# Kernel optimization log

Hardware: AMD Instinct MI355X
Metric: run time of the kernel (lower is better)

The kernel has to match this reference:

```python
"""Two layers of a hybrid decoder trunk with parallel head groups (Hymba-style).

Each layer is one conditioned mixer sub-layer with sandwich RMSNorm:
  (shift, scale, gate) = silu(c) @ W_ada + b_ada                       c: (BATCH, D_MODEL)
  h = RMSNorm_pre(x) * (1 + scale) + shift                             x: (BATCH, SEQ, D_MODEL)
  [x_rnn | g_rnn | x_pool | g_pool] = h @ W_in                         single combined input projection
  y_rnn  = RG-LRU(causal depthwise conv4(x_rnn)) * silu(g_rnn)         8 heads x 128
  y_pool = LayerScale(blockdiag(trailing multi-scale mean(x_pool) - x_pool)) * silu(g_pool)
                                                                       4 groups x 256, windows 2/4/8/16
  y = concat(y_rnn, y_pool) @ W_out                                    single output projection
  x = x + gate * RMSNorm_post(y)
All mixing is causal. Output: (BATCH, SEQ, D_MODEL).
"""
import jax
import jax.numpy as jnp
from jax import lax

D_MODEL = 1024
BATCH = 8
SEQ = 4096
DEPTH = 2

D_RNN = D_MODEL
D_POOL = D_MODEL
D_MIX = D_RNN + D_POOL
N_RNN_HEADS = 8
RNN_HEAD_DIM = D_RNN // N_RNN_HEADS
CONV_WIDTH = 4
LRU_C = 8.0
POOL_WINDOWS = (2, 4, 8, 16)
N_POOL_GROUPS = len(POOL_WINDOWS)
POOL_GROUP_DIM = D_POOL // N_POOL_GROUPS
NORM_EPS = 1e-6


def rmsnorm(x, g):
    xf = x.astype(jnp.float32)
    y = xf * lax.rsqrt(jnp.mean(xf * xf, axis=-1, keepdims=True) + NORM_EPS)
    return (y * g.astype(jnp.float32)).astype(x.dtype)


def causal_depthwise_conv(x, w, b):
    y = lax.conv_general_dilated(
        x, w[:, None, :].astype(x.dtype), window_strides=(1,),
        padding=[(CONV_WIDTH - 1, 0)],
        dimension_numbers=("NWC", "WIO", "NWC"),
        feature_group_count=x.shape[-1])
    return y + b


def rg_lru(x, w_a, b_a, w_x, b_x, lam):
    B, S, _ = x.shape
    xh = x.reshape(B, S, N_RNN_HEADS, RNN_HEAD_DIM)
    r = jax.nn.sigmoid(jnp.einsum("bshi,hij->bshj", xh, w_a) + b_a).reshape(B, S, D_RNN)
    i = jax.nn.sigmoid(jnp.einsum("bshi,hij->bshj", xh, w_x) + b_x).reshape(B, S, D_RNN)
    log_a = -LRU_C * r.astype(jnp.float32) * jax.nn.softplus(-lam.astype(jnp.float32))
    a = jnp.exp(log_a)
    mult = jnp.sqrt(-jnp.expm1(2.0 * log_a))
    u = mult * (i * x).astype(jnp.float32)

    def step(h, inp):
        a_t, u_t = inp
        h = a_t * h + u_t
        return h, h

    h0 = jnp.zeros((B, D_RNN), jnp.float32)
    _, hs = lax.scan(step, h0, (jnp.swapaxes(a, 0, 1), jnp.swapaxes(u, 0, 1)))
    return jnp.swapaxes(hs, 0, 1).astype(x.dtype)


def multi_scale_pool(x, w, b, scale):
    B, S, _ = x.shape
    xg = x.reshape(B, S, N_POOL_GROUPS, POOL_GROUP_DIM).astype(jnp.float32)
    cs = jnp.cumsum(xg, axis=1)
    t = jnp.arange(S)
    means = []
    for g, win in enumerate(POOL_WINDOWS):
        csg = cs[:, :, g]
        lagged = jnp.pad(csg, ((0, 0), (win, 0), (0, 0)))[:, :S]
        count = jnp.minimum(t + 1, win).astype(jnp.float32)[None, :, None]
        means.append((csg - lagged) / count)
    pooled = (jnp.stack(means, axis=2) - xg).astype(x.dtype)
    y = jnp.einsum("bsgi,gij->bsgj", pooled, w) + b
    return y.reshape(B, S, D_POOL) * scale


def setup_inputs(seed: int = 0) -> dict:
    key = jax.random.key(seed)
    ks = jax.random.split(key, 24)
    f32 = jnp.float32
    nrm = lambda k, shape, s: jax.random.normal(k, shape, f32) * s
    L = DEPTH
    x = jax.random.normal(ks[0], (BATCH, SEQ, D_MODEL), f32)
    c = jax.random.normal(ks[1], (BATCH, D_MODEL), f32)
    ada_w = nrm(ks[2], (L, D_MODEL, 3 * D_MODEL), 0.5 * D_MODEL ** -0.5)
    ada_b = nrm(ks[3], (L, 3 * D_MODEL), 0.01)
    pre_norm_g = 1.0 + nrm(ks[4], (L, D_MODEL), 0.05)
    w_in = nrm(ks[5], (L, D_MODEL, 2 * D_MIX), D_MODEL ** -0.5)
    conv_w = nrm(ks[6], (L, CONV_WIDTH, D_RNN), CONV_WIDTH ** -0.5)
    conv_b = nrm(ks[7], (L, D_RNN), 0.01)
    gate_a_w = nrm(ks[8], (L, N_RNN_HEADS, RNN_HEAD_DIM, RNN_HEAD_DIM), RNN_HEAD_DIM ** -0.5)
    gate_a_b = nrm(ks[9], (L, N_RNN_HEADS, RNN_HEAD_DIM), 0.01)
    gate_x_w = nrm(ks[10], (L, N_RNN_HEADS, RNN_HEAD_DIM, RNN_HEAD_DIM), RNN_HEAD_DIM ** -0.5)
    gate_x_b = nrm(ks[11], (L, N_RNN_HEADS, RNN_HEAD_DIM), 0.01)
    a_c = jax.random.uniform(ks[12], (L, D_RNN), f32, 0.9, 0.999)
    a0 = a_c ** (1.0 / LRU_C)
    lru_lambda = jnp.log(a0) - jnp.log1p(-a0)
    pool_w = nrm(ks[13], (L, N_POOL_GROUPS, POOL_GROUP_DIM, POOL_GROUP_DIM), POOL_GROUP_DIM ** -0.5)
    pool_b = nrm(ks[14], (L, N_POOL_GROUPS, POOL_GROUP_DIM), 0.01)
    pool_scale = jax.random.uniform(ks[15], (L, D_POOL), f32, 0.5, 1.5)
    w_out = nrm(ks[16], (L, D_MIX, D_MODEL), D_MIX ** -0.5)
    post_norm_g = 1.0 + nrm(ks[17], (L, D_MODEL), 0.05)
    return {"x": x, "c": c, "ada_w": ada_w, "ada_b": ada_b, "pre_norm_g": pre_norm_g,
            "w_in": w_in, "conv_w": conv_w, "conv_b": conv_b,
            "gate_a_w": gate_a_w, "gate_a_b": gate_a_b, "gate_x_w": gate_x_w, "gate_x_b": gate_x_b,
            "lru_lambda": lru_lambda, "pool_w": pool_w, "pool_b": pool_b, "pool_scale": pool_scale,
            "w_out": w_out, "post_norm_g": post_norm_g}


def reference(x, c, ada_w, ada_b, pre_norm_g, w_in, conv_w, conv_b,
              gate_a_w, gate_a_b, gate_x_w, gate_x_b, lru_lambda,
              pool_w, pool_b, pool_scale, w_out, post_norm_g):
    c_act = jax.nn.silu(c)
    for l in range(DEPTH):
        mod = c_act @ ada_w[l] + ada_b[l]
        shift, scale, gate = jnp.split(mod, 3, axis=-1)
        h = rmsnorm(x, pre_norm_g[l]) * (1.0 + scale[:, None, :]) + shift[:, None, :]
        proj = h @ w_in[l]
        x_rnn, g_rnn, x_pool, g_pool = jnp.split(
            proj, [D_RNN, 2 * D_RNN, 2 * D_RNN + D_POOL], axis=-1)
        u = causal_depthwise_conv(x_rnn, conv_w[l], conv_b[l])
        y_rnn = rg_lru(u, gate_a_w[l], gate_a_b[l], gate_x_w[l], gate_x_b[l],
                       lru_lambda[l]) * jax.nn.silu(g_rnn)
        y_pool = multi_scale_pool(x_pool, pool_w[l], pool_b[l], pool_scale[l]) * jax.nn.silu(g_pool)
        y = jnp.concatenate([y_rnn, y_pool], axis=-1) @ w_out[l]
        x = x + gate[:, None, :] * rmsnorm(y, post_norm_g[l])
    return x
```

## Files before the change

kernel.hip:

```cpp
#include <hip/hip_runtime.h>
#include <hip/hip_cooperative_groups.h>
#include <cstdio>
#include <cstdint>
namespace cg = cooperative_groups;
__device__ __forceinline__ int opaque_tid() { int t = threadIdx.x; asm volatile("" : "+v"(t)); return t; }
#if defined(__HIP_DEVICE_COMPILE__)
#pragma clang attribute push (__attribute__((target("no-packed-fp32-ops"))), apply_to = function)
#endif
__device__ __forceinline__ float u2f(unsigned x) { return __builtin_bit_cast(float, x); }
__device__ __forceinline__ float i2f(int x) { return __builtin_bit_cast(float, x); }
__device__ __forceinline__ int f2i(float x) { return __builtin_bit_cast(int, x); }
__device__ __forceinline__ int lane_id_() { return (int)__builtin_amdgcn_mbcnt_hi(~0u, __builtin_amdgcn_mbcnt_lo(~0u, 0u)); }
__device__ __forceinline__ float shfl_xor_(float v, int o) { return i2f(__builtin_amdgcn_ds_bpermute((lane_id_() ^ o) << 2, f2i(v))); }
__device__ __forceinline__ float row_last_(float v) { return i2f(__builtin_amdgcn_ds_bpermute((lane_id_() | 15) << 2, f2i(v))); }
__device__ __forceinline__ void sync_threads_() { __builtin_amdgcn_fence(__ATOMIC_RELEASE, "workgroup"); __builtin_amdgcn_s_barrier(); __builtin_amdgcn_fence(__ATOMIC_ACQUIRE, "workgroup"); }
namespace pg8 {
#define PG8_LAS __attribute__((address_space(3)))
typedef unsigned short bf16_t;
typedef short bf16x8 __attribute__((ext_vector_type(8)));
typedef float f32x4 __attribute__((ext_vector_type(4)));
typedef unsigned u32x4 __attribute__((ext_vector_type(4)));
constexpr int BM = 256, BK = 64, HALF = 128, HTB = HALF * BK * 2  , STAGE_BYTES = 8 * HTB, NXCD = 8, WGM = 8;

__host__ __device__ __forceinline__ int lds_byte(int r, int c) { const int st = (r >> 4) * 2 + (c >> 5), rr = r & 15, cc = c & 31, ob = rr * 64 + cc * 2; return st * 1024 + (ob ^ (((ob >> 9) & 1) << 5)); }
// ... 136 lines not shown
            PG8_LDB(B1, 1, 1); PG8_STAGE(PG8_SB(1, 0), b3, voffB);
            PG8_BAR; PG8_WAIT_L(0); PG8_MMA(0, 1, At, B1); PG8_BAR;
            PG8_LDA(At, 1, 1); PG8_STAGE(PG8_SA(1, 0), a3, voffA);
            PG8_BAR; PG8_WAIT_L(0); PG8_MMA(1, 0, At, B0); PG8_BAR; PG8_SCHED;
            PG8_STAGE(PG8_SB(1, 1), b3 + hstep, voffB);
            PG8_WAIT_V(6); PG8_BAR; PG8_MMA(1, 1, At, B1); PG8_BAR;
            }
        }
        if constexpr (ALIGN_EPI) { if (wr == 0) PG8_BAR; }
        if constexpr (!Epi::AFTER_DRAIN) { E(acc, cur, wr, wc, fr, fq); S.done(cur); }
        if (!has_next) break;
#pragma unroll
        for (int a = 0; a < 2; ++a)
#pragma unroll
            for (int b = 0; b < 2; ++b)
#pragma unroll
                for (int m = 0; m < 4; ++m)
#pragma unroll
                    for (int n = 0; n < 2; ++n) acc[a][b][m][n] = (f32x4){0.f, 0.f, 0.f, 0.f};
        cur = nxt; cA = nA; cB = nB; ++ui;
        if constexpr (ALIGN_EPI) { if (wr == 1) PG8_BAR; }
    }
    PG8_WAIT_V(0);
    if constexpr (!ALIGN_EPI) { if (wr == 0) PG8_BAR; }
    PG8_BAR;
    if constexpr (Epi::AFTER_DRAIN) { E.fused(acc, cur, wr, wc, fr, fq, lds, wid, lane); S.done(cur); }
#undef PG8_SA
#undef PG8_SB
#undef PG8_STAGE
#undef PG8_LDA
#undef PG8_LDB
#undef PG8_MMA
#undef PG8_WAIT_V
#undef PG8_WAIT_L
#undef PG8_BAR
#undef PG8_SCHED
}
}
#ifndef PG8_SP2
#define PG8_SP2 true
#endif
#ifndef PG8_ALIGN
#define PG8_ALIGN true
#endif
#ifndef MK_N_LAUNCHES
#define MK_N_LAUNCHES 1
#endif

constexpr int NB = 8, SEQ = 4096, D = 1024, T = NB * SEQ, NPROJ = 4096, DMIX = 2048;
constexpr int NPH = 10;
constexpr float EPS = 1e-6f;
constexpr size_t MiB = 1u << 20;
constexpr size_t WS_WIN = 0, WS_WOUT = 16 * MiB, WS_GW = 24 * MiB, WS_PW = 25 * MiB, WS_MOD = 26 * MiB;
constexpr size_t WS_H = 32 * MiB, WS_YCAT = 96 * MiB, WS_PROJ = 224 * MiB, WS_Y = WS_PROJ, WS_U = WS_H, WS_END = 480 * MiB;
constexpr size_t WS_CTL = 28 * MiB, CTL_BYTES = 16384;
constexpr int LDS_BYTES = 147456, LDS_BST_OFF = 131072 + 64;

#define LAS __attribute__((address_space(3)))
typedef unsigned short bf16;
typedef float f32x4 __attribute__((ext_vector_type(4)));
typedef float f32x2 __attribute__((ext_vector_type(2)));
typedef unsigned u32x4 __attribute__((ext_vector_type(4)));
typedef unsigned u32x2 __attribute__((ext_vector_type(2)));
typedef short bf16x8 __attribute__((ext_vector_type(8)));

struct Args { const float* in[18]; float* out; unsigned char* ws; int ph_lo, ph_hi; };

__device__ __forceinline__ unsigned pk2(float lo, float hi) { return pg8::cvt_pk_bf16(lo, hi); }
__device__ __forceinline__ float bflo(unsigned w) { return u2f(w << 16); }
__device__ __forceinline__ float bfhi(unsigned w) { return u2f(w & 0xffff0000u); }
__device__ __forceinline__ float wave_sum(float v) {
#pragma unroll
    for (int o = 1; o < 64; o <<= 1) v += shfl_xor_(v, o);
    return v;
}
__device__ __forceinline__ float sigmoidf_(float x) { return 1.0f / (1.0f + __expf(-x)); }
__device__ __forceinline__ float siluf_(float x) { return x / (1.0f + __expf(-x)); }

__device__ __forceinline__ void transpose_tile(const float* W, int K, int N, bf16* WT, LAS float* scr, int k0, int n0, int drow, int lane) {
    {
        f32x4 v[8];
#pragma unroll
        for (int i = 0; i < 8; ++i) v[i] = *(const f32x4*)(W + (size_t)(k0 + (lane >> 3) + 8 * i) * N + n0 + (lane & 7) * 4);
#pragma unroll
        for (int i = 0; i < 8; ++i) { LAS float* d = scr + ((lane >> 3) + 8 * i) * 33 + (lane & 7) * 4; d[0] = v[i].x; d[1] = v[i].y; d[2] = v[i].z; d[3] = v[i].w; }
    }
    asm volatile("s_waitcnt lgkmcnt(0)" ::: "memory");
    const int c = lane & 7;
#pragma unroll
    for (int j = 0; j < 4; ++j) { const int n = (lane >> 3) + 8 * j; const LAS float* s = scr + (8 * c) * 33 + n;
        u32x4 o; o.x = pk2(s[0 * 33], s[1 * 33]); o.y = pk2(s[2 * 33], s[3 * 33]); o.z = pk2(s[4 * 33], s[5 * 33]); o.w = pk2(s[6 * 33], s[7 * 33]);
        *(u32x4*)(WT + (size_t)(drow + n) * K + k0 + 8 * c) = o; }
    asm volatile("s_waitcnt lgkmcnt(0)" ::: "memory");
}
__device__ __forceinline__ void transpose_item(const float* W, int K, int N, bf16* WT, LAS float* scr, int item, int lane) {
    const int nblk = N / 32, kb = item / nblk, nb = item % nblk;
    transpose_tile(W, K, N, WT, scr, 64 * kb, 32 * nb, 32 * nb, lane);
}

__device__ __forceinline__ void phase_prep(const Args& a, LAS unsigned char* lds) {
    const int tid = opaque_tid(), lane = tid & 63, wv = tid >> 6;
    const int G = gridDim.x;
    unsigned char* ws = a.ws;
    {
        LAS float* sc = (LAS float*)lds;
        LAS float* red = (LAS float*)(lds + 32768);
        const float* c = a.in[1]; const float* ada_w = a.in[2]; const float* ada_b = a.in[3];
        float* MOD = (float*)(ws + WS_MOD);
        if ((int)blockIdx.x < 192) {
            for (int i = tid; i < 8192; i += 512) sc[i] = siluf_(c[i]);
            sync_threads_();
            for (int unit = blockIdx.x; unit < 192; unit += G) {
                const int l = unit / 96, cb = (unit % 96) * 32, cl = tid & 31, ks = tid >> 5;
                const float* wp = ada_w + (size_t)l * 1024 * 3072 + (size_t)(ks * 64) * 3072 + cb + cl;
                float acc[8];
#pragma unroll
                for (int b = 0; b < 8; ++b) acc[b] = 0.f;
#pragma unroll 16
                for (int k = 0; k < 64; ++k) { const float w = wp[(size_t)k * 3072];
#pragma unroll
                    for (int b = 0; b < 8; ++b) acc[b] += sc[b * 1024 + ks * 64 + k] * w; }
#pragma unroll
                for (int b = 0; b < 8; ++b) red[(ks * 8 + b) * 32 + cl] = acc[b];
                sync_threads_();
                if (tid < 256) { const int b = tid >> 5; float s = 0.f;
#pragma unroll
                    for (int k2 = 0; k2 < 16; ++k2) s += red[(k2 * 8 + b) * 32 + cl];
                    MOD[(l * 8 + b) * 3072 + cb + cl] = s + ada_b[l * 3072 + cb + cl]; }
                sync_threads_();
            }
        }
        sync_threads_();
    }
    {
        LAS float* scr = (LAS float*)(lds + wv * 16384);
        const int gw = blockIdx.x * 8 + wv, NGW = G * 8;
        constexpr int I_IN = (1024 / 64) * (4096 / 32), I_OUT = (2048 / 64) * (1024 / 32);
        for (int it = gw; it < 2 * (I_IN + I_OUT); it += NGW) {
            int r = it;
            if (r < 2 * I_IN) { const int l = r / I_IN; r -= l * I_IN;
                transpose_item(a.in[5] + (size_t)l * 1024 * 4096, 1024, 4096, (bf16*)(ws + WS_WIN) + (size_t)l * 4096 * 1024, scr, r, lane); }
            else { r -= 2 * I_IN; const int l = r / I_OUT; r -= l * I_OUT;
                transpose_item(a.in[16] + (size_t)l * 2048 * 1024, 2048, 1024, (bf16*)(ws + WS_WOUT) + (size_t)l * 1024 * 2048, scr, r, lane); }
        }
    }
    {
        LAS float* scr = (LAS float*)(lds + wv * 16384);
        const int gw = blockIdx.x * 8 + wv, NGW = G * 8;
        bf16* GWp = (bf16*)(ws + WS_GW); bf16* PWp = (bf16*)(ws + WS_PW);
        for (int it = NGW - 1 - gw; it < 512; it += NGW) {
            if (it < 256) { const int lh = it >> 4, r = it & 15, gate = r >> 3, kb = (r >> 2) & 1, q = r & 3;
                transpose_tile((gate ? a.in[10] : a.in[8]) + (size_t)lh * 128 * 128, 128, 128, GWp + (size_t)lh * 4 * 64 * 128, scr, 64 * kb, 32 * q, q * 64 + gate * 32, lane); }
            else { const int r = it - 256, lg = r >> 5, kb = (r >> 3) & 3, nb = r & 7;
                transpose_tile(a.in[13] + (size_t)lg * 256 * 256, 256, 256, PWp + (size_t)lg * 256 * 256, scr, 64 * kb, 32 * nb, 32 * nb, lane); }
        }
    }
}

constexpr int RPW = 4;
__device__ __forceinline__ void phase_h0(const Args& a) {
    const int tid = opaque_tid(), lane = tid & 63, wv = tid >> 6;
    const int gw = blockIdx.x * 8 + wv, NGW = gridDim.x * 8;
    const float* x = a.in[0]; const float* g = a.in[4]; const float* MOD = (const float*)(a.ws + WS_MOD);
    bf16* H = (bf16*)(a.ws + WS_H);
    for (int m0 = gw * RPW; m0 < T; m0 += NGW * RPW) {
        f32x4 v[RPW][4];
#pragma unroll
        for (int r = 0; r < RPW; ++r) { const f32x4* xr = (const f32x4*)(x + (size_t)(m0 + r) * D) + lane;
#pragma unroll
            for (int j = 0; j < 4; ++j) v[r][j] = __builtin_nontemporal_load(xr + 64 * j); }
        const int b = m0 >> 12;
        const float* sh = MOD + (size_t)b * 3072; const float* scl = sh + 1024;
#pragma unroll
        for (int r = 0; r < RPW; ++r) {
            float ss = 0.f;
#pragma unroll
            for (int j = 0; j < 4; ++j) ss += (v[r][j].x * v[r][j].x + v[r][j].y * v[r][j].y) + (v[r][j].z * v[r][j].z + v[r][j].w * v[r][j].w);
            const float rstd = 1.0f / __builtin_sqrtf(wave_sum(ss) * (1.0f / D) + EPS);
            u32x2* o = (u32x2*)(H + (size_t)(m0 + r) * D) + lane;
#pragma unroll
            for (int j = 0; j < 4; ++j) { const int col = 4 * lane + 256 * j;
                const f32x4 gg = *(const f32x4*)(g + col), s4 = *(const f32x4*)(scl + col), h4 = *(const f32x4*)(sh + col);
                const f32x4 rr = v[r][j] * rstd * gg * (s4 + 1.0f) + h4;
                u32x2 w; w.x = pk2(rr.x, rr.y); w.y = pk2(rr.z, rr.w); o[64 * j] = w; }
        }
    }
}

__device__ __forceinline__ void phase_post(const Args& a, int l) {
    const int tid = opaque_tid(), lane = tid & 63, wv = tid >> 6;
    const int gw = blockIdx.x * 8 + wv, NGW = gridDim.x * 8;
    const float* xin = (l == 0) ? a.in[0] : a.out; float* out = a.out;
    const bf16* Y = (const bf16*)(a.ws + WS_Y); bf16* H = (bf16*)(a.ws + WS_H);
    const float* MOD = (const float*)(a.ws + WS_MOD);
    const float* gpost = a.in[17] + l * D; const float* gpre = a.in[4] + (l + 1) * D;
    for (int m0 = gw * RPW; m0 < T; m0 += NGW * RPW) {
        f32x4 xv[RPW][4]; u32x2 yw[RPW][4];
#pragma unroll
        for (int r = 0; r < RPW; ++r) { const f32x4* xr = (const f32x4*)(xin + (size_t)(m0 + r) * D) + lane; const u32x2* yr = (const u32x2*)(Y + (size_t)(m0 + r) * D) + lane;
#pragma unroll
            for (int j = 0; j < 4; ++j) { xv[r][j] = xr[64 * j]; yw[r][j] = yr[64 * j]; } }
        const int b = m0 >> 12;
        const float* gate = MOD + (size_t)(l * 8 + b) * 3072 + 2048;
        const float* sh = MOD + (size_t)(8 + b) * 3072; const float* scl = sh + 1024;
#pragma unroll
        for (int r = 0; r < RPW; ++r) {
            f32x4 yv[4]; float ss = 0.f;
#pragma unroll
            for (int j = 0; j < 4; ++j) { const u32x2 w = yw[r][j]; yv[j] = (f32x4){bflo(w.x), bfhi(w.x), bflo(w.y), bfhi(w.y)};
                ss += (yv[j].x * yv[j].x + yv[j].y * yv[j].y) + (yv[j].z * yv[j].z + yv[j].w * yv[j].w); }
            const float rstd = 1.0f / __builtin_sqrtf(wave_sum(ss) * (1.0f / D) + EPS);
            float ss2 = 0.f;
#pragma unroll
            for (int j = 0; j < 4; ++j) { const int col = 4 * lane + 256 * j;
                const f32x4 gp = *(const f32x4*)(gpost + col), gt = *(const f32x4*)(gate + col);
                const f32x4 xn = xv[r][j] + gt * (yv[j] * rstd * gp);
                xv[r][j] = xn;
                if (l == 0) *((f32x4*)(out + (size_t)(m0 + r) * D + col)) = xn;
                else __builtin_nontemporal_store(xn, (f32x4*)(out + (size_t)(m0 + r) * D + col));
                ss2 += (xn.x * xn.x + xn.y * xn.y) + (xn.z * xn.z + xn.w * xn.w); }
            if (l == 0) {
                const float rstd2 = 1.0f / __builtin_sqrtf(wave_sum(ss2) * (1.0f / D) + EPS);
                u32x2* o = (u32x2*)(H + (size_t)(m0 + r) * D) + lane;
#pragma unroll
                for (int j = 0; j < 4; ++j) { const int col = 4 * lane + 256 * j;
                    const f32x4 gg = *(const f32x4*)(gpre + col), s4 = *(const f32x4*)(scl + col), h4 = *(const f32x4*)(sh + col);
                    const f32x4 rr = xv[r][j] * rstd2 * gg * (s4 + 1.0f) + h4;
                    u32x2 w; w.x = pk2(rr.x, rr.y); w.y = pk2(rr.z, rr.w); o[64 * j] = w; }
            }
        }
    }
}
#define XB_TMO      128
#define XB_XCNT(j)  (256  + 64 * (j))
#define XB_XSUB(j)  (1280 + 64 * (j))
#define XB_XGEN(j)  (2304 + 64 * (j))
#define XB_TOP      3328
#define XB_TOPGEN   3392
#define XCD_BAR_WORDS 3456
#define XB_SPIN_CAP (1u << 18)

__device__ __forceinline__ unsigned xb_ld(unsigned* p)              { return __hip_atomic_load(p, __ATOMIC_RELAXED, __HIP_MEMORY_SCOPE_AGENT); }
__device__ __forceinline__ unsigned xb_add(unsigned* p, unsigned v) { return __hip_atomic_fetch_add(p, v, __ATOMIC_RELAXED, __HIP_MEMORY_SCOPE_AGENT); }
__device__ __forceinline__ unsigned xb_xcc_id() { return (unsigned)__builtin_amdgcn_s_getreg((3 << 11) | 20) & 0xFu; }
#define XB_SPIN(cond, bar) do { unsigned _sp = 0; while (cond) { __builtin_amdgcn_s_sleep(1); \
    if ((++_sp & 255u) == 0u) { if (xb_ld(&(bar)[XB_TMO])) break; if (_sp > XB_SPIN_CAP) { xb_add(&(bar)[XB_TMO], 1u); break; } } } } while (0)

struct XcdBarrier {
    unsigned* bar; unsigned x;
    volatile LAS unsigned* st;
};

__device__ __forceinline__ XcdBarrier xcd_barrier_post(unsigned* bar, volatile LAS unsigned* st) {
    XcdBarrier b; b.bar = bar; b.x = xb_xcc_id(); b.st = st;
    if (threadIdx.x == 0) (void)xb_add(&bar[XB_XCNT(b.x)], 1u);
    return b;
}
__device__ __forceinline__ void xcd_barrier_complete(unsigned* bar, unsigned x, unsigned& nloc, unsigned& nx) {
    const unsigned G = gridDim.x * gridDim.y * gridDim.z;
    unsigned sum, cnt, mine, sp = 0u;
    for (;;) {
        sum = 0u; cnt = 0u; mine = 0u;
#pragma unroll
        for (unsigned j = 0; j < 16; ++j) { const unsigned c = xb_ld(&bar[XB_XCNT(j)]); sum += c; cnt += (c > 0u) ? 1u : 0u; mine = (j == x) ? c : mine; }
        if (sum == G) break;
        __builtin_amdgcn_s_sleep(1);
        if ((++sp & 255u) == 0u) { if (xb_ld(&bar[XB_TMO])) break; if (sp > XB_SPIN_CAP) { xb_add(&bar[XB_TMO], 1u); break; } }
    }
    nloc = mine > 0u ? mine : 1u; nx = cnt > 0u ? cnt : 1u;
}

__device__ __forceinline__ void xcd_barrier(const XcdBarrier& b) {
    asm volatile("s_waitcnt vmcnt(0)" ::: "memory");
    sync_threads_();
    if (threadIdx.x == 0) {
        unsigned* bar = b.bar;
        __builtin_amdgcn_s_waitcnt(0);
        unsigned nloc = b.st[0], nx = b.st[1];
        if (nloc == 0u) { xcd_barrier_complete(bar, b.x, nloc, nx); b.st[0] = nloc; b.st[1] = nx; }
        const unsigned old = xb_add(&bar[XB_XSUB(b.x)], 1u);
        const unsigned gen = old / nloc;
        if (old + 1u == (gen + 1u) * nloc) {
            __builtin_amdgcn_fence(__ATOMIC_RELEASE, "agent");
            asm volatile("s_waitcnt vmcnt(0)" ::: "memory");
            const unsigned og = xb_add(&bar[XB_TOP], 1u);
            const unsigned tg = og / nx;
            if (og + 1u == (tg + 1u) * nx) xb_add(&bar[XB_TOPGEN], 1u);
            else XB_SPIN(xb_ld(&bar[XB_TOPGEN]) == tg, bar);
            __builtin_amdgcn_fence(__ATOMIC_ACQUIRE, "agent");
            xb_add(&bar[XB_XGEN(b.x)], 1u);
            asm volatile("s_waitcnt vmcnt(0)" ::: "memory");
        } else {
            XB_SPIN(xb_ld(&bar[XB_XGEN(b.x)]) == gen, bar);
            __builtin_amdgcn_fence(__ATOMIC_ACQUIRE, "agent");
            asm volatile("s_waitcnt vmcnt(0)" ::: "memory");
        }
    }
    sync_threads_();
}

#define LDS_BARRIER() do { asm volatile("s_waitcnt lgkmcnt(0)" ::: "memory"); __builtin_amdgcn_s_barrier(); asm volatile("" ::: "memory"); } while (0)
constexpr int XROW = 272;
constexpr int CROW = 132;
constexpr int R_XT = 0, R_UT = 35840, R_AT = 70656, R_VT = 87552, R_EP = 104448, R_CWT = 105472, R_WG = 108032;
template <int D> __device__ __forceinline__ float dpp_row_shr(float old, float src) {
    return i2f(__builtin_amdgcn_update_dpp(f2i(old), f2i(src), 0x110 | D, 0xf, 0xf, false)); }
__device__ __forceinline__ float softplus_small_(float e) { return (e < 0.03f) ? e * (1.0f + e * (-0.5f + e * (0.33333334f + e * (-0.25f + e * 0.2f)))) : __builtin_logf(1.0f + e); }
__device__ __forceinline__ float fast_sigmoid(float x) { return __builtin_amdgcn_rcpf(1.0f + __builtin_amdgcn_exp2f(-1.4426950408889634f * x)); }
__device__ __forceinline__ void rnn_unit(const Args& a, int l, int u, LAS unsigned char* lds) {
    const int tid = opaque_tid(), lane = tid & 63, wv = tid >> 6, fr = lane & 15, fq = lane >> 4;
    const int xcd = u & 7, jj = u >> 3, q = jj & 3, bh = (jj >> 2) * 8 + xcd, b = bh >> 3, h = bh & 7;
    const bf16* PROJ = (const bf16*)(a.ws + WS_PROJ); bf16* YCAT = (bf16*)(a.ws + WS_YCAT);
    const bf16* xr_base = PROJ + (size_t)(b * SEQ) * NPROJ + h * 128;
    const bf16* gr_base = PROJ + (size_t)(b * SEQ) * NPROJ + 1024 + h * 128 + q * 32;
    bf16* y_base = YCAT + (size_t)(b * SEQ) * DMIX + h * 128 + q * 32;
    LAS unsigned char* XT = lds + R_XT; LAS unsigned char* UT = lds + R_UT;
    LAS float* AT = (LAS float*)(lds + R_AT); LAS float* VT = (LAS float*)(lds + R_VT);
    LAS float* EP = (LAS float*)(lds + R_EP);
    LAS unsigned char* WG = lds + R_WG;
    {
        const bf16* gw = (const bf16*)(a.ws + WS_GW) + (size_t)((l * 8 + h) * 4 + q) * 64 * 128;
#pragma unroll
        for (int i = 0; i < 2; ++i) { const int id = tid + 512 * i, row = id >> 4, cc = id & 15; *(LAS u32x4*)(WG + row * XROW + cc * 16) = *(const u32x4*)(gw + row * 128 + cc * 8); }
    }
    const int ck = tid & 15, tg = tid >> 4;
    LAS float* CWT = (LAS float*)(lds + R_CWT);
    for (int i = tid; i < 640; i += 512) { const int r = i >> 7, c = i & 127;
        CWT[i] = (r < 4) ? a.in[6][(size_t)l * 4 * 1024 + r * 1024 + h * 128 + c] : a.in[7][(size_t)l * 1024 + h * 128 + c]; }
    if (tid < 96) {
        const int r = tid >> 5, c = tid & 31, ch = h * 128 + q * 32 + c; float v;
        if (r == 0) v = a.in[9][l * 1024 + ch];
        else if (r == 1) v = a.in[11][l * 1024 + ch];
        else v = 8.0f * 1.4426950408889634f * softplus_small_(__builtin_expf(-a.in[12][l * 1024 + ch]));
        EP[r * 32 + c] = v;
    }
    u32x4 pf[4], pfh = (u32x4){0u, 0u, 0u, 0u};
#pragma unroll
    for (int i = 0; i < 4; ++i) { const int id = tid + 512 * i, row = id >> 4, cc = id & 15; pf[i] = *(const u32x4*)(xr_base + (size_t)row * NPROJ + cc * 8); }
    const int sc_ci = lane >> 4, sc_sg = lane & 15, sc_c = wv * 4 + sc_ci;
    float hcar = 0.f;
    unsigned gcur[8], gnext[8];
#pragma unroll
    for (int j = 0; j < 8; ++j) gcur[j] = gr_base[(size_t)(sc_sg * 8 + j) * NPROJ + sc_c];
#pragma unroll
    for (int j = 0; j < 8; ++j) asm volatile("" : "+v"(gcur[j]));
#pragma unroll
    for (int i = 0; i < 4; ++i) { const int id = tid + 512 * i, row = id >> 4, cc = id & 15; *(LAS u32x4*)(XT + (3 + row) * XROW + cc * 16) = pf[i]; }
    if (tid < 48) *(LAS u32x4*)(XT + (tid >> 4) * XROW + (tid & 15) * 16) = pfh;
    for (int tile = 0; tile < SEQ / 128; ++tile) {
        const int t0 = tile * 128;
        LDS_BARRIER();
        {
            const int t0n = (tile + 1 < SEQ / 128) ? t0 + 128 : t0;
#pragma unroll
            for (int i = 0; i < 4; ++i) { const int id = tid + 512 * i, row = id >> 4, cc = id & 15; pf[i] = *(const u32x4*)(xr_base + (size_t)(t0n + row) * NPROJ + cc * 8); }
            if (tid < 48) pfh = *(const u32x4*)(xr_base + (size_t)(t0n - 3 + (tid >> 4)) * NPROJ + (tid & 15) * 8);
        }
        {
            const int t1 = (tile + 1 < SEQ / 128) ? t0 + 128 : t0;
#pragma unroll
            for (int j = 0; j < 8; ++j) gnext[j] = gr_base[(size_t)(t1 + sc_sg * 8 + j) * NPROJ + sc_c];
        }
        {
            f32x2 o[4][4], cw[4][4];
            {
                const f32x4 b0 = *(const LAS f32x4*)(CWT + 4 * 128 + ck * 8), b1 = *(const LAS f32x4*)(CWT + 4 * 128 + ck * 8 + 4);
#pragma unroll
                for (int i = 0; i < 4; ++i) { o[i][0] = (f32x2){b0.x, b0.y}; o[i][1] = (f32x2){b0.z, b0.w}; o[i][2] = (f32x2){b1.x, b1.y}; o[i][3] = (f32x2){b1.z, b1.w}; }
            }
#pragma unroll
            for (int k = 0; k < 4; ++k) { const f32x4 w0 = *(const LAS f32x4*)(CWT + k * 128 + ck * 8), w1 = *(const LAS f32x4*)(CWT + k * 128 + ck * 8 + 4);
                cw[k][0] = (f32x2){w0.x, w0.y}; cw[k][1] = (f32x2){w0.z, w0.w}; cw[k][2] = (f32x2){w1.x, w1.y}; cw[k][3] = (f32x2){w1.z, w1.w}; }
#pragma unroll
            for (int r = 0; r < 7; ++r) {
                const u32x4 w = *(const LAS u32x4*)(XT + (tg * 4 + r) * XROW + ck * 16);
                const f32x2 xv[4] = {(f32x2){bflo(w.x), bfhi(w.x)}, (f32x2){bflo(w.y), bfhi(w.y)}, (f32x2){bflo(w.z), bfhi(w.z)}, (f32x2){bflo(w.w), bfhi(w.w)}};
#pragma unroll
                for (int i = 0; i < 4; ++i) { const int k = r - i; if (k >= 0 && k < 4) {
#pragma unroll
                    for (int e = 0; e < 4; ++e) o[i][e] = __builtin_elementwise_fma(cw[k][e], xv[e], o[i][e]); } }
            }
#pragma unroll
            for (int i = 0; i < 4; ++i) { u32x4 w; w.x = pk2(o[i][0].x, o[i][0].y); w.y = pk2(o[i][1].x, o[i][1].y); w.z = pk2(o[i][2].x, o[i][2].y); w.w = pk2(o[i][3].x, o[i][3].y);
                *(LAS u32x4*)(UT + (tg * 4 + i) * XROW + ck * 16) = w; }
        }
        asm volatile("s_waitcnt lgkmcnt(0)" ::: "memory");
        {
            f32x4 acc[4];
#pragma unroll
            for (int nb = 0; nb < 4; ++nb) acc[nb] = (f32x4){0.f, 0.f, 0.f, 0.f};
#pragma unroll
            for (int kb = 0; kb < 4; ++kb) { const bf16x8 uf = *(const LAS bf16x8*)(UT + (wv * 16 + fr) * XROW + kb * 64 + fq * 16);
#pragma unroll
                for (int nb = 0; nb < 4; ++nb) acc[nb] = __builtin_amdgcn_mfma_f32_16x16x32_bf16(*(const LAS bf16x8*)(WG + (nb * 16 + fr) * XROW + kb * 64 + fq * 16), uf, acc[nb], 0, 0, 0); }
            const int tk = wv * 16 + fr;
#pragma unroll
            for (int nb2 = 0; nb2 < 2; ++nb2) {
                const int c0 = nb2 * 16 + 4 * fq;
                const u32x2 uw = *(const LAS u32x2*)(UT + tk * XROW + (q * 32 + c0) * 2);
                const f32x4 uu = (f32x4){bflo(uw.x), bfhi(uw.x), bflo(uw.y), bfhi(uw.y)};
                const f32x4 ra = acc[nb2] + *(const LAS f32x4*)(EP + c0), rx = acc[nb2 + 2] + *(const LAS f32x4*)(EP + 32 + c0), sp8 = *(const LAS f32x4*)(EP + 64 + c0);
#pragma unroll
                for (int e = 0; e < 4; ++e) { const float r = fast_sigmoid(ra[e]), ig = fast_sigmoid(rx[e]);
                    const float av = __builtin_amdgcn_exp2f(-r * sp8[e]);
                    const float m2 = __builtin_fmaxf(__builtin_fmaf(-av, av, 1.0f), 0.f);
                    AT[(c0 + e) * CROW + tk] = av; VT[(c0 + e) * CROW + tk] = __builtin_amdgcn_sqrtf(m2) * (ig * uu[e]); }
            }
        }
        LDS_BARRIER();
        {
            const f32x4 a0 = *(const LAS f32x4*)(AT + sc_c * CROW + sc_sg * 8), a1 = *(const LAS f32x4*)(AT + sc_c * CROW + sc_sg * 8 + 4);
            const f32x4 v0 = *(const LAS f32x4*)(VT + sc_c * CROW + sc_sg * 8), v1 = *(const LAS f32x4*)(VT + sc_c * CROW + sc_sg * 8 + 4);
            const float av[8] = {a0.x, a0.y, a0.z, a0.w, a1.x, a1.y, a1.z, a1.w}, vv[8] = {v0.x, v0.y, v0.z, v0.w, v1.x, v1.y, v1.z, v1.w};
            float hl[8], pp[8]; float hcur = 0.f, pcur = 1.f;
#pragma unroll
            for (int j = 0; j < 8; ++j) { hcur = __builtin_fmaf(av[j], hcur, vv[j]); pcur *= av[j]; hl[j] = hcur; pp[j] = pcur; }
            float P = pcur, H = hcur;
            { float Pp = dpp_row_shr<1>(1.f, P), Hp = dpp_row_shr<1>(0.f, H); H = __builtin_fmaf(P, Hp, H); P *= Pp;
              Pp = dpp_row_shr<2>(1.f, P); Hp = dpp_row_shr<2>(0.f, H); H = __builtin_fmaf(P, Hp, H); P *= Pp;
              Pp = dpp_row_shr<4>(1.f, P); Hp = dpp_row_shr<4>(0.f, H); H = __builtin_fmaf(P, Hp, H); P *= Pp;
              Pp = dpp_row_shr<8>(1.f, P); Hp = dpp_row_shr<8>(0.f, H); H = __builtin_fmaf(P, Hp, H); P *= Pp; }
            const float Pe = dpp_row_shr<1>(1.f, P), He = dpp_row_shr<1>(0.f, H);
            const float carry = __builtin_fmaf(Pe, hcar, He);
            const float hend = __builtin_fmaf(P, hcar, H);
            hcar = row_last_(hend);
#pragma unroll
            for (int j = 0; j < 8; ++j) { const float hv = __builtin_fmaf(pp[j], carry, hl[j]); const float gv = u2f(gcur[j] << 16);
                const float yv = hv * gv * fast_sigmoid(gv);
                y_base[(size_t)(t0 + sc_sg * 8 + j) * DMIX + sc_c] = (bf16)(pk2(yv, 0.f) & 0xffffu); }
        }
#pragma unroll
        for (int i = 0; i < 4; ++i) { const int id = tid + 512 * i, row = id >> 4, cc = id & 15; *(LAS u32x4*)(XT + (3 + row) * XROW + cc * 16) = pf[i]; }
        if (tid < 48) *(LAS u32x4*)(XT + (tid >> 4) * XROW + (tid & 15) * 16) = pfh;
#pragma unroll
        for (int j = 0; j < 8; ++j) gcur[j] = gnext[j];
    }
    LDS_BARRIER();
}

constexpr int PROW = 528;
constexpr int R_XP = 0, R_PT = 42240;
__device__ __forceinline__ void pool_units(const Args& a, int l, int u, LAS unsigned char* lds) {
    const int tid = opaque_tid(), lane = tid & 63, wv = tid >> 6, fr = lane & 15, fq = lane >> 4;
    const int g = u & 3, bi = u >> 2, win = 2 << g;
    const bf16* PROJ = (const bf16*)(a.ws + WS_PROJ); bf16* YCAT = (bf16*)(a.ws + WS_YCAT);
    LAS unsigned char* XP = lds + R_XP; LAS unsigned char* PT = lds + R_PT;
    const bf16* pw = (const bf16*)(a.ws + WS_PW) + (size_t)(l * 4 + g) * 256 * 256;
    bf16x8 Wf[2][8];
#pragma unroll
    for (int nb = 0; nb < 2; ++nb)
#pragma unroll
        for (int kb = 0; kb < 8; ++kb) Wf[nb][kb] = *(const bf16x8*)(pw + (size_t)(wv * 32 + nb * 16 + fr) * 256 + kb * 32 + fq * 8);
    f32x4 pb[2], ps[2];
#pragma unroll
    for (int nb = 0; nb < 2; ++nb) { const int n = wv * 32 + nb * 16 + 4 * fq;
        pb[nb] = *(const f32x4*)(a.in[14] + (size_t)l * 1024 + g * 256 + n); ps[nb] = *(const f32x4*)(a.in[15] + (size_t)l * 1024 + g * 256 + n); }
    const int ck = tid & 31, tg = tid >> 5;
    u32x4 pf[5];
    {
        const int tile = bi * 8, b = tile >> 6, t0 = (tile & 63) * 64;
        const bf16* xp_base = PROJ + (size_t)(b * SEQ) * NPROJ + 2048 + g * 256;
#pragma unroll
        for (int i = 0; i < 5; ++i) { const int id = tid + 512 * i, row = id >> 5, cc = id & 31, t = t0 - 16 + row;
            const u32x4 v = *(const u32x4*)(xp_base + (size_t)(t < 0 ? 0 : t) * NPROJ + cc * 8); pf[i] = (t < 0) ? (u32x4){0u, 0u, 0u, 0u} : v; }
    }
#pragma unroll
    for (int i = 0; i < 5; ++i) { const int id = tid + 512 * i, row = id >> 5, cc = id & 31; *(LAS u32x4*)(XP + row * PROW + cc * 16) = pf[i]; }
    u32x2 gp[4][2];
    {
        const int tile = bi * 8, b = tile >> 6, t0 = (tile & 63) * 64;
        const bf16* gp_base0 = PROJ + (size_t)(b * SEQ) * NPROJ + 3072 + g * 256;
#pragma unroll
        for (int tb = 0; tb < 4; ++tb)
#pragma unroll
            for (int nb = 0; nb < 2; ++nb) { gp[tb][nb] = *(const u32x2*)(gp_base0 + (size_t)(t0 + tb * 16 + fr) * NPROJ + wv * 32 + nb * 16 + 4 * fq);
                asm volatile("" : "+v"(gp[tb][nb])); }
    }
    for (int it = 0; it < 8; ++it) {
        const int tile = bi * 8 + it, b = tile >> 6, t0 = (tile & 63) * 64;
        bf16* y_base = YCAT + (size_t)(b * SEQ) * DMIX + 1024 + g * 256;
        LDS_BARRIER();
        {
            const int tile2 = bi * 8 + ((it + 1 < 8) ? it + 1 : it), b2 = tile2 >> 6, t02 = (tile2 & 63) * 64;
            const bf16* xp_base = PROJ + (size_t)(b2 * SEQ) * NPROJ + 2048 + g * 256;
#pragma unroll
            for (int i = 0; i < 5; ++i) { const int id = tid + 512 * i, row = id >> 5, cc = id & 31, t = t02 - 16 + row;
                const u32x4 v = *(const u32x4*)(xp_base + (size_t)(t < 0 ? 0 : t) * NPROJ + cc * 8); pf[i] = (t < 0) ? (u32x4){0u, 0u, 0u, 0u} : v; }
        }
        u32x2 gpn[4][2];
        {
            const int tile2 = bi * 8 + ((it + 1 < 8) ? it + 1 : it), b2 = tile2 >> 6, t02 = (tile2 & 63) * 64;
            const bf16* gp_base2 = PROJ + (size_t)(b2 * SEQ) * NPROJ + 3072 + g * 256;
#pragma unroll
            for (int tb = 0; tb < 4; ++tb)
#pragma unroll
                for (int nb = 0; nb < 2; ++nb) gpn[tb][nb] = *(const u32x2*)(gp_base2 + (size_t)(t02 + tb * 16 + fr) * NPROJ + wv * 32 + nb * 16 + 4 * fq);
        }
        {
            float s[8];
#pragma unroll
            for (int e = 0; e < 8; ++e) s[e] = 0.f;
            const int r0 = tg * 4 + 16;
            for (int r = r0 - win + 1; r < r0; ++r) { const u32x4 w = *(const LAS u32x4*)(XP + r * PROW + ck * 16);
                s[0] += bflo(w.x); s[1] += bfhi(w.x); s[2] += bflo(w.y); s[3] += bfhi(w.y); s[4] += bflo(w.z); s[5] += bfhi(w.z); s[6] += bflo(w.w); s[7] += bfhi(w.w); }
#pragma unroll
            for (int i = 0; i < 4; ++i) {
                const u32x4 w = *(const LAS u32x4*)(XP + (r0 + i) * PROW + ck * 16);
                const float xv[8] = {bflo(w.x), bfhi(w.x), bflo(w.y), bfhi(w.y), bflo(w.z), bfhi(w.z), bflo(w.w), bfhi(w.w)};
                const int t = t0 + tg * 4 + i; const float inv = __builtin_amdgcn_rcpf((float)((t + 1 < win) ? (t + 1) : win));
                float p[8];
#pragma unroll
                for (int e = 0; e < 8; ++e) { s[e] += xv[e]; p[e] = __builtin_fmaf(s[e], inv, -xv[e]); }
                u32x4 o; o.x = pk2(p[0], p[1]); o.y = pk2(p[2], p[3]); o.z = pk2(p[4], p[5]); o.w = pk2(p[6], p[7]);
                *(LAS u32x4*)(PT + (tg * 4 + i) * PROW + ck * 16) = o;
                const u32x4 wo = *(const LAS u32x4*)(XP + (r0 + i - win + 1) * PROW + ck * 16);
                s[0] -= bflo(wo.x); s[1] -= bfhi(wo.x); s[2] -= bflo(wo.y); s[3] -= bfhi(wo.y); s[4] -= bflo(wo.z); s[5] -= bfhi(wo.z); s[6] -= bflo(wo.w); s[7] -= bfhi(wo.w);
            }
        }
        LDS_BARRIER();
#pragma unroll
        for (int tb = 0; tb < 4; ++tb) {
            f32x4 acc[2] = {(f32x4){0.f, 0.f, 0.f, 0.f}, (f32x4){0.f, 0.f, 0.f, 0.f}};
#pragma unroll
            for (int kb = 0; kb < 8; ++kb) { const bf16x8 pfm = *(const LAS bf16x8*)(PT + (tb * 16 + fr) * PROW + kb * 64 + fq * 16);
#pragma unroll
                for (int nb = 0; nb < 2; ++nb) acc[nb] = __builtin_amdgcn_mfma_f32_16x16x32_bf16(Wf[nb][kb], pfm, acc[nb], 0, 0, 0); }
            const int t = t0 + tb * 16 + fr;
#pragma unroll
            for (int nb = 0; nb < 2; ++nb) { const int n = wv * 32 + nb * 16 + 4 * fq;
                const u32x2 gw2 = gp[tb][nb];
                const f32x4 gv = (f32x4){bflo(gw2.x), bfhi(gw2.x), bflo(gw2.y), bfhi(gw2.y)};
                f32x4 r = (acc[nb] + pb[nb]) * ps[nb];
#pragma unroll
                for (int e = 0; e < 4; ++e) r[e] *= gv[e] * fast_sigmoid(gv[e]);
                u32x2 o; o.x = pk2(r.x, r.y); o.y = pk2(r.z, r.w);
                *(u32x2*)(y_base + (size_t)t * DMIX + n) = o; }
        }
#pragma unroll
        for (int i = 0; i < 5; ++i) { const int id = tid + 512 * i, row = id >> 5, cc = id & 31; *(LAS u32x4*)(XP + row * PROW + cc * 16) = pf[i]; }
#pragma unroll
        for (int tb = 0; tb < 4; ++tb)
#pragma unroll
            for (int nb = 0; nb < 2; ++nb) gp[tb][nb] = gpn[tb][nb];
    }
    LDS_BARRIER();
}

__device__ __forceinline__ void phase_mixer(const Args& a, int l, LAS unsigned char* lds) {
#ifndef MK_MIX
#define MK_MIX 3
#endif
#ifndef MK_DBL_RNN
#define MK_DBL_RNN 0
#endif
#ifndef MK_DBL_POOL
#define MK_DBL_POOL 0
#endif
    for (int rep = 0; rep < 1 + ((l == 0) ? MK_DBL_RNN : 0); ++rep) for (int u = blockIdx.x; u < 256; u += gridDim.x) rnn_unit(a, l, u, lds);
    for (int rep = 0; rep < 1 + ((l == 0) ? MK_DBL_POOL : 0); ++rep) for (int u = blockIdx.x; u < 256; u += gridDim.x) pool_units(a, l, u, lds);
}
#ifndef MK_DBL_PH
#define MK_DBL_PH -1
#endif
#ifndef MK_MASK
#define MK_MASK 63
#endif
__global__ void __launch_bounds__(512, 2) mk_fwd(Args a) {
    extern __shared__ __attribute__((aligned(16))) unsigned char lds_raw[];
    LAS unsigned char* lds = (LAS unsigned char*)lds_raw;
    cg::grid_group grid = cg::this_grid();
    volatile LAS unsigned* bst = (volatile LAS unsigned*)(lds + LDS_BST_OFF);
    if (threadIdx.x < 4) bst[threadIdx.x] = 0u;
    sync_threads_();
    XcdBarrier xbar = xcd_barrier_post((unsigned*)(a.ws + WS_CTL), bst);
#define GRID_BAR() do { if (a.ph_hi - a.ph_lo > 64) grid.sync(); else xcd_barrier(xbar); } while (0)
    for (int ph = a.ph_lo; ph < a.ph_hi; ++ph) {
#if MK_DBL_PH >= 0
      for (int rep = 0; rep < ((ph == MK_DBL_PH) ? 2 : 1); ++rep) {
        if (rep) GRID_BAR();
#endif
        if (ph == 0) { if (MK_MASK & 1) phase_prep(a, lds); }
        else if (ph == 1) { if (MK_MASK & 2) phase_h0(a); }
        else {
            const int l = (ph - 2) >> 2, sub = (ph - 2) & 3;
            if (sub == 0) { if (MK_MASK & 4) {
                pg8::Gemm g{(const pg8::bf16_t*)(a.ws + WS_H), (const pg8::bf16_t*)(a.ws + WS_WIN) + (size_t)l * NPROJ * D, T, NPROJ, D};
                pg8::StaticOrder S; S.init(T, NPROJ, gridDim.x, (int)blockIdx.x);
                pg8::EpiBf16<0> E{(pg8::bf16_t*)(a.ws + WS_PROJ), NPROJ, nullptr, 0, 0, 1.f};
                pg8::gemm_phase<pg8::EpiBf16<0>, pg8::StaticOrder, PG8_ALIGN, PG8_SP2>(lds, g, S, E); }
            } else if (sub == 1) {
                if (MK_MASK & 8) phase_mixer(a, l, lds);
            } else if (sub == 2) { if (MK_MASK & 16) {
                pg8::Gemm g{(const pg8::bf16_t*)(a.ws + WS_YCAT), (const pg8::bf16_t*)(a.ws + WS_WOUT) + (size_t)l * D * DMIX, T, D, DMIX};
                pg8::StaticOrder S; S.init(T, D, gridDim.x, (int)blockIdx.x);
                pg8::EpiBf16<0> E{(pg8::bf16_t*)(a.ws + WS_Y), D, nullptr, 0, 0, 1.f};
                pg8::gemm_phase<pg8::EpiBf16<0>, pg8::StaticOrder, PG8_ALIGN, PG8_SP2>(lds, g, S, E); }
            } else {
                if (MK_MASK & 32) phase_post(a, l);
            }
        }
#if MK_DBL_PH >= 0
      }
#endif
        if (ph + 1 < a.ph_hi) GRID_BAR();
    }
}

#if defined(__HIP_DEVICE_COMPILE__)
#pragma clang attribute pop
#endif

extern "C" void kernel_launch(void* const* d_in, const int* in_sizes, int n_in, void* d_out, int out_size, void* d_ws, size_t ws_size, hipStream_t stream) {
    static int grid = 0;
    if (grid == 0) {
        if (n_in != 18 || in_sizes[0] != T * D || out_size != T * D || ws_size < WS_END) {
            fprintf(stderr, "kernel_launch: unexpected shapes (n_in %d, in0 %d, out %d, ws %zu); nothing launched\n", n_in, n_in > 0 ? in_sizes[0] : -1, out_size, ws_size); grid = -1; return; }
        int dev = 0, cus = 0, per_cu = 0;
        if (hipGetDevice(&dev) != hipSuccess || hipDeviceGetAttribute(&cus, hipDeviceAttributeMultiprocessorCount, dev) != hipSuccess) { grid = -1; return; }
        if (hipFuncSetAttribute((const void*)mk_fwd, hipFuncAttributeMaxDynamicSharedMemorySize, LDS_BYTES) != hipSuccess) { fprintf(stderr, "kernel_launch: hipFuncSetAttribute failed\n"); grid = -1; return; }
        if (hipOccupancyMaxActiveBlocksPerMultiprocessor(&per_cu, (const void*)mk_fwd, 512, LDS_BYTES) != hipSuccess || per_cu < 1) { fprintf(stderr, "kernel_launch: occupancy query says %d blocks per CU\n", per_cu); per_cu = 1; }
        (void)hipGetLastError();
        grid = cus;
    }
    if (grid < 0) return;
    Args a{};
    for (int i = 0; i < 18; ++i) a.in[i] = (const float*)d_in[i];
    a.out = (float*)d_out; a.ws = (unsigned char*)d_ws;
    if (hipMemsetAsync((char*)d_ws + WS_CTL, 0, CTL_BYTES, stream) != hipSuccess) { fprintf(stderr, "kernel_launch: memset of the barrier words failed\n"); return; }
#if MK_N_LAUNCHES == 1
    a.ph_lo = 0; a.ph_hi = NPH;
    void* args[] = {&a};
    const hipError_t e = hipLaunchCooperativeKernel((const void*)mk_fwd, dim3(grid), dim3(512), args, LDS_BYTES, stream);
    if (e != hipSuccess) fprintf(stderr, "kernel_launch: cooperative launch failed: %s (grid %d)\n", hipGetErrorString(e), grid);
#else
    for (int ph = 0; ph < NPH; ++ph) {
        a.ph_lo = ph; a.ph_hi = ph + 1;
        hipLaunchKernelGGL(mk_fwd, dim3(grid), dim3(512), LDS_BYTES, stream, a);
    }
#endif
}
```

Measured before the change: 1.423 ms.

## Stage RG-LRU gate loads and output stores through LDS transpose; keep gate weights in registers

Replaces per-element 2-byte strided global loads of the silu gate and 2-byte strided stores of the RNN output with coalesced 16-byte global accesses, transposed through new LDS tiles (GT for gates, YT for outputs). Output stores are deferred by one tile and flushed after the loop. The gate-projection weights for the MFMA are now held in registers (Wf) instead of being reread from LDS each tile. This adds LDS traffic, bank-conflict-prone 2-byte transposes and register pressure in exchange for much more efficient global memory transactions.

New measurement: 1.298 ms. 8.8% less time.

```diff
diff --git a/kernel.hip b/kernel.hip
--- a/kernel.hip
+++ b/kernel.hip
@@ -462,7 +462,7 @@
 #define LDS_BARRIER() do { asm volatile("s_waitcnt lgkmcnt(0)" ::: "memory"); __builtin_amdgcn_s_barrier(); asm volatile("" ::: "memory"); } while (0)
 constexpr int XROW = 272;
 constexpr int CROW = 132;
-constexpr int R_XT = 0, R_UT = 35840, R_AT = 70656, R_VT = 87552, R_EP = 104448, R_CWT = 105472, R_WG = 108032;
+constexpr int R_XT = 0, R_UT = 35840, R_AT = 70656, R_VT = 87552, R_EP = 104448, R_CWT = 105472, R_GT = 108032, R_YT = 116736;
 template <int D> __device__ __forceinline__ float dpp_row_shr(float old, float src) {
     return i2f(__builtin_amdgcn_update_dpp(f2i(old), f2i(src), 0x110 | D, 0xf, 0xf, false)); }
 __device__ __forceinline__ float softplus_small_(float e) { return (e < 0.03f) ? e * (1.0f + e * (-0.5f + e * (0.33333334f + e * (-0.25f + e * 0.2f)))) : __builtin_logf(1.0f + e); }
@@ -476,17 +476,21 @@
     bf16* y_base = YCAT + (size_t)(b * SEQ) * DMIX + h * 128 + q * 32;
     LAS unsigned char* XT = lds + R_XT; LAS unsigned char* UT = lds + R_UT;
     LAS float* AT = (LAS float*)(lds + R_AT); LAS float* VT = (LAS float*)(lds + R_VT);
-    LAS float* EP = (LAS float*)(lds + R_EP);
-    LAS unsigned char* WG = lds + R_WG;
-    {
-        const bf16* gw = (const bf16*)(a.ws + WS_GW) + (size_t)((l * 8 + h) * 4 + q) * 64 * 128;
-#pragma unroll
-        for (int i = 0; i < 2; ++i) { const int id = tid + 512 * i, row = id >> 4, cc = id & 15; *(LAS u32x4*)(WG + row * XROW + cc * 16) = *(const u32x4*)(gw + row * 128 + cc * 8); }
-    }
+    LAS unsigned char* GT = lds + R_GT; LAS unsigned char* YT = lds + R_YT;
+    const int io_tk = tid >> 2, io_cq = tid & 3;
     const int ck = tid & 15, tg = tid >> 4;
     LAS float* CWT = (LAS float*)(lds + R_CWT);
     for (int i = tid; i < 640; i += 512) { const int r = i >> 7, c = i & 127;
         CWT[i] = (r < 4) ? a.in[6][(size_t)l * 4 * 1024 + r * 1024 + h * 128 + c] : a.in[7][(size_t)l * 1024 + h * 128 + c]; }
+    bf16x8 Wf[4][4];
+    {
+        const bf16* gwp = (const bf16*)(a.ws + WS_GW) + (size_t)((l * 8 + h) * 4 + q) * 64 * 128;
+#pragma unroll
+        for (int nb = 0; nb < 4; ++nb)
+#pragma unroll
+            for (int kb = 0; kb < 4; ++kb) Wf[nb][kb] = *(const bf16x8*)(gwp + (nb * 16 + fr) * 128 + kb * 32 + fq * 8);
+    }
+    LAS float* EP = (LAS float*)(lds + R_EP);
     if (tid < 96) {
         const int r = tid >> 5, c = tid & 31, ch = h * 128 + q * 32 + c; float v;
         if (r == 0) v = a.in[9][l * 1024 + ch];
@@ -497,13 +501,9 @@
     u32x4 pf[4], pfh = (u32x4){0u, 0u, 0u, 0u};
 #pragma unroll
     for (int i = 0; i < 4; ++i) { const int id = tid + 512 * i, row = id >> 4, cc = id & 15; pf[i] = *(const u32x4*)(xr_base + (size_t)row * NPROJ + cc * 8); }
+    u32x4 gpf = *(const u32x4*)(gr_base + (size_t)io_tk * NPROJ + io_cq * 8);
     const int sc_ci = lane >> 4, sc_sg = lane & 15, sc_c = wv * 4 + sc_ci;
     float hcar = 0.f;
-    unsigned gcur[8], gnext[8];
-#pragma unroll
-    for (int j = 0; j < 8; ++j) gcur[j] = gr_base[(size_t)(sc_sg * 8 + j) * NPROJ + sc_c];
-#pragma unroll
-    for (int j = 0; j < 8; ++j) asm volatile("" : "+v"(gcur[j]));
 #pragma unroll
     for (int i = 0; i < 4; ++i) { const int id = tid + 512 * i, row = id >> 4, cc = id & 15; *(LAS u32x4*)(XT + (3 + row) * XROW + cc * 16) = pf[i]; }
     if (tid < 48) *(LAS u32x4*)(XT + (tid >> 4) * XROW + (tid & 15) * 16) = pfh;
@@ -517,9 +517,19 @@
             if (tid < 48) pfh = *(const u32x4*)(xr_base + (size_t)(t0n - 3 + (tid >> 4)) * NPROJ + (tid & 15) * 8);
         }
         {
+            if (tile > 0) {
+                unsigned short yv_[8];
+#pragma unroll
+                for (int e = 0; e < 8; ++e) yv_[e] = *(const LAS unsigned short*)(YT + (io_cq * 8 + e) * XROW + io_tk * 2);
+                u32x4 w; w.x = yv_[0] | ((unsigned)yv_[1] << 16); w.y = yv_[2] | ((unsigned)yv_[3] << 16); w.z = yv_[4] | ((unsigned)yv_[5] << 16); w.w = yv_[6] | ((unsigned)yv_[7] << 16);
+                *(u32x4*)(y_base + (size_t)(t0 - 128 + io_tk) * DMIX + io_cq * 8) = w;
+            }
+            const unsigned gwv[4] = {gpf.x, gpf.y, gpf.z, gpf.w};
+#pragma unroll
+            for (int e2 = 0; e2 < 4; ++e2) { *(LAS unsigned short*)(GT + (io_cq * 8 + 2 * e2) * XROW + io_tk * 2) = (unsigned short)(gwv[e2] & 0xffffu);
+                *(LAS unsigned short*)(GT + (io_cq * 8 + 2 * e2 + 1) * XROW + io_tk * 2) = (unsigned short)(gwv[e2] >> 16); }
             const int t1 = (tile + 1 < SEQ / 128) ? t0 + 128 : t0;
-#pragma unroll
-            for (int j = 0; j < 8; ++j) gnext[j] = gr_base[(size_t)(t1 + sc_sg * 8 + j) * NPROJ + sc_c];
+            gpf = *(const u32x4*)(gr_base + (size_t)(t1 + io_tk) * NPROJ + io_cq * 8);
         }
         {
             f32x2 o[4][4], cw[4][4];
@@ -552,7 +562,7 @@
 #pragma unroll
             for (int kb = 0; kb < 4; ++kb) { const bf16x8 uf = *(const LAS bf16x8*)(UT + (wv * 16 + fr) * XROW + kb * 64 + fq * 16);
 #pragma unroll
-                for (int nb = 0; nb < 4; ++nb) acc[nb] = __builtin_amdgcn_mfma_f32_16x16x32_bf16(*(const LAS bf16x8*)(WG + (nb * 16 + fr) * XROW + kb * 64 + fq * 16), uf, acc[nb], 0, 0, 0); }
+                for (int nb = 0; nb < 4; ++nb) acc[nb] = __builtin_amdgcn_mfma_f32_16x16x32_bf16(Wf[nb][kb], uf, acc[nb], 0, 0, 0); }
             const int tk = wv * 16 + fr;
 #pragma unroll
             for (int nb2 = 0; nb2 < 2; ++nb2) {
@@ -584,16 +594,25 @@
             const float carry = __builtin_fmaf(Pe, hcar, He);
             const float hend = __builtin_fmaf(P, hcar, H);
             hcar = row_last_(hend);
-#pragma unroll
-            for (int j = 0; j < 8; ++j) { const float hv = __builtin_fmaf(pp[j], carry, hl[j]); const float gv = u2f(gcur[j] << 16);
-                const float yv = hv * gv * fast_sigmoid(gv);
-                y_base[(size_t)(t0 + sc_sg * 8 + j) * DMIX + sc_c] = (bf16)(pk2(yv, 0.f) & 0xffffu); }
+            const u32x4 gq = *(const LAS u32x4*)(GT + sc_c * XROW + sc_sg * 16);
+            const float gvv[8] = {bflo(gq.x), bfhi(gq.x), bflo(gq.y), bfhi(gq.y), bflo(gq.z), bfhi(gq.z), bflo(gq.w), bfhi(gq.w)};
+            float yy[8];
+#pragma unroll
+            for (int j = 0; j < 8; ++j) { const float hv = __builtin_fmaf(pp[j], carry, hl[j]); yy[j] = hv * gvv[j] * fast_sigmoid(gvv[j]); }
+            u32x4 yw_; yw_.x = pk2(yy[0], yy[1]); yw_.y = pk2(yy[2], yy[3]); yw_.z = pk2(yy[4], yy[5]); yw_.w = pk2(yy[6], yy[7]);
+            *(LAS u32x4*)(YT + sc_c * XROW + sc_sg * 16) = yw_;
         }
 #pragma unroll
         for (int i = 0; i < 4; ++i) { const int id = tid + 512 * i, row = id >> 4, cc = id & 15; *(LAS u32x4*)(XT + (3 + row) * XROW + cc * 16) = pf[i]; }
         if (tid < 48) *(LAS u32x4*)(XT + (tid >> 4) * XROW + (tid & 15) * 16) = pfh;
-#pragma unroll
-        for (int j = 0; j < 8; ++j) gcur[j] = gnext[j];
+    }
+    LDS_BARRIER();
+    {
+        unsigned short yv_[8];
+#pragma unroll
+        for (int e = 0; e < 8; ++e) yv_[e] = *(const LAS unsigned short*)(YT + (io_cq * 8 + e) * XROW + io_tk * 2);
+        u32x4 w; w.x = yv_[0] | ((unsigned)yv_[1] << 16); w.y = yv_[2] | ((unsigned)yv_[3] << 16); w.z = yv_[4] | ((unsigned)yv_[5] << 16); w.w = yv_[6] | ((unsigned)yv_[7] << 16);
+        *(u32x4*)(y_base + (size_t)(SEQ - 128 + io_tk) * DMIX + io_cq * 8) = w;
     }
     LDS_BARRIER();
 }
```
